# Kernel optimization log

Measured on AMD Instinct MI355X. Metric: run time of the kernel, lower is better.

The kernel has to match this reference:

```python
"""Two layers of a hybrid diffusion / flow-matching backbone over latent tokens with an un-noised context prefix.

Each layer: adaLN-modulated RMSNorm -> ONE combined input projection whose columns are partitioned into
three parallel head groups (differential attention | FNet Fourier mixing | Conformer convolution module) ->
concatenation over head groups -> ONE output projection -> gated residual; then adaLN-modulated RMSNorm ->
SwiGLU FFN -> gated residual. Context tokens use the same weights, are modulated by c_ctx, and read only
context tokens; latent queries attend in one softmax to all latent keys plus all context keys.

Inputs: x (BATCH, SEQ, D_MODEL), c (BATCH, D_MODEL), ctx (BATCH, CTX_LEN, D_MODEL), c_ctx (D_MODEL,),
plus per-layer parameters stacked along a leading DEPTH axis.
Output: latent stream (BATCH, SEQ, D_MODEL) after the final RMSNorm.
"""
import math
import jax
import jax.numpy as jnp
from jax import lax

D_MODEL = 1024
BATCH = 8
SEQ = 2048
DEPTH = 2

GRID_W = 64
CTX_LEN = 256

ATTN_QK_DIM = 64
ATTN_V_DIM = 2 * ATTN_QK_DIM
ATTN_WIDTH = D_MODEL // 2
ATTN_HEADS = ATTN_WIDTH // ATTN_V_DIM
QK_WIDTH = ATTN_HEADS * ATTN_QK_DIM
FOURIER_WIDTH = D_MODEL // 4
FOURIER_GROUPS = 4
FOURIER_GROUP_DIM = FOURIER_WIDTH // FOURIER_GROUPS
CONV_WIDTH = D_MODEL // 4
CONV_GROUPS = 4
CONV_GROUP_DIM = CONV_WIDTH // CONV_GROUPS
CONV_K = 31
MIX_WIDTH = ATTN_WIDTH + FOURIER_WIDTH + CONV_WIDTH
IN_WIDTH = 4 * QK_WIDTH + ATTN_WIDTH + FOURIER_WIDTH + 2 * CONV_WIDTH
D_FF = -(-8 * D_MODEL // (3 * 256)) * 256
Q_BLOCK = 128
ROPE_BASE = 10000.0
EPS = 1e-6


def rms_norm(x, g):
    xf = x.astype(jnp.float32)
    y = xf * lax.rsqrt(jnp.mean(xf * xf, axis=-1, keepdims=True) + EPS)
    return (y * g.astype(jnp.float32)).astype(x.dtype)


def axial_rope_tables(rows):
    row = jnp.repeat(jnp.arange(rows, dtype=jnp.float32), GRID_W)
    col = jnp.tile(jnp.arange(GRID_W, dtype=jnp.float32), rows)
    n_freq = ATTN_QK_DIM // 4
    inv_freq = ROPE_BASE ** (-jnp.arange(n_freq, dtype=jnp.float32) / n_freq)
    ang = jnp.concatenate([row[:, None] * inv_freq, col[:, None] * inv_freq], axis=-1)
    return jnp.cos(ang), jnp.sin(ang)


def apply_axial_rope(x, cos, sin):
    b, n, h, d = x.shape
    xr = x.reshape(b, n, h, 2, 2, d // 4)
    x1, x2 = xr[..., 0, :], xr[..., 1, :]
    cs = cos.reshape(1, n, 1, 2, d // 4).astype(x.dtype)
    sn = sin.reshape(1, n, 1, 2, d // 4).astype(x.dtype)
    out = jnp.stack([x1 * cs - x2 * sn, x2 * cs + x1 * sn], axis=-2)
    return out.reshape(b, n, h, d)


def diff_attention(q1, q2, k1, k2, v, lam):
    scale = ATTN_QK_DIM ** -0.5
    s1 = jnp.einsum('bhqd,bhkd->bhqk', q1, k1, preferred_element_type=jnp.float32) * scale
    s2 = jnp.einsum('bhqd,bhkd->bhqk', q2, k2, preferred_element_type=jnp.float32) * scale
    p = jax.nn.softmax(s1, axis=-1) - lam * jax.nn.softmax(s2, axis=-1)
    return jnp.einsum('bhqk,bhkv->bhqv', p.astype(v.dtype), v)


def blocked_diff_attention(q1, q2, k1, k2, v, lam):
    b, h, n, dk = q1.shape
    nblk = n // Q_BLOCK
    def to_blocks(q):
        return q.reshape(b, h, nblk, Q_BLOCK, dk).transpose(2, 0, 1, 3, 4)
    out = lax.map(lambda qs: diff_attention(qs[0], qs[1], k1, k2, v, lam), (to_blocks(q1), to_blocks(q2)))
    return out.transpose(1, 2, 0, 3, 4).reshape(b, h, n, ATTN_V_DIM)


def fourier_mix(u, w_f):
    b, n, _ = u.shape
    ug = u.astype(jnp.float32).reshape(b, n, FOURIER_GROUPS, FOURIER_GROUP_DIM)
    f = jnp.fft.fftn(ug, axes=(1, 3), norm='ortho').real.astype(u.dtype)
    y = jnp.einsum('bngc,gcd->bngd', f, w_f)
    return y.reshape(b, n, FOURIER_WIDTH)


def conformer_conv(u, conv_w, conv_b, ln_g, ln_b, w_pw2):
    b, n, _ = u.shape
    a, gate = jnp.split(u, 2, axis=-1)
    z = a * jax.nn.sigmoid(gate)
    z = lax.conv_general_dilated(z, conv_w[:, None, :].astype(z.dtype), window_strides=(1,),
                                 padding=[(CONV_K // 2, CONV_K // 2)],
                                 dimension_numbers=('NWC', 'WIO', 'NWC'),
                                 feature_group_count=CONV_WIDTH) + conv_b
    zf = z.astype(jnp.float32).reshape(b, n, CONV_GROUPS, CONV_GROUP_DIM)
    mu = jnp.mean(zf, axis=-1, keepdims=True)
    var = jnp.mean(jnp.square(zf - mu), axis=-1, keepdims=True)
    zn = ((zf - mu) * lax.rsqrt(var + EPS)).reshape(b, n, CONV_WIDTH)
    zn = zn * ln_g.astype(jnp.float32) + ln_b.astype(jnp.float32)
    return jax.nn.silu(zn).astype(u.dtype) @ w_pw2


def hybrid_mixer(h_lat, h_ctx, cos, sin, w_in, lq1, lk1, lq2, lk2, subln_g, w_fourier,
                 conv_w, conv_b, ln_g, ln_b, w_conv_out, w_out, layer_idx, need_ctx_out):
    lam_init = 0.8 - 0.6 * math.exp(-0.3 * layer_idx)
    lam = (jnp.exp(jnp.sum(lq1.astype(jnp.float32) * lk1.astype(jnp.float32)))
           - jnp.exp(jnp.sum(lq2.astype(jnp.float32) * lk2.astype(jnp.float32))) + lam_init)
    split_at = (QK_WIDTH, 2 * QK_WIDTH, 3 * QK_WIDTH, 4 * QK_WIDTH, 4 * QK_WIDTH + ATTN_WIDTH,
                4 * QK_WIDTH + ATTN_WIDTH + FOURIER_WIDTH)

    def project(h):
        return jnp.split(h @ w_in, split_at, axis=-1)

    def heads(t, dh):
        b, n, _ = t.shape
        return t.reshape(b, n, ATTN_HEADS, dh)

    def plain(t, dh):
        return heads(t, dh).transpose(0, 2, 1, 3)

    def rope(t):
        return apply_axial_rope(heads(t, ATTN_QK_DIM), cos, sin).transpose(0, 2, 1, 3)

    q1l, q2l, k1l, k2l, vl, ufl, ucl = project(h_lat)
    q1c, q2c, k1c, k2c, vc, ufc, ucc = project(h_ctx)
    k1_ctx, k2_ctx, v_ctx = plain(k1c, ATTN_QK_DIM), plain(k2c, ATTN_QK_DIM), plain(vc, ATTN_V_DIM)
    k1_all = jnp.concatenate([k1_ctx, rope(k1l)], axis=2)
    k2_all = jnp.concatenate([k2_ctx, rope(k2l)], axis=2)
    v_all = jnp.concatenate([v_ctx, plain(vl, ATTN_V_DIM)], axis=2)
    o_lat = blocked_diff_attention(rope(q1l), rope(q2l), k1_all, k2_all, v_all, lam)

    def finish(o_attn, uf, uc):
        o = rms_norm(o_attn, subln_g) * (1.0 - lam_init)
        b, h, n, dv = o.shape
        o = o.transpose(0, 2, 1, 3).reshape(b, n, h * dv)
        yf = fourier_mix(uf, w_fourier)
        yc = conformer_conv(uc, conv_w, conv_b, ln_g, ln_b, w_conv_out)
        return jnp.concatenate([o, yf, yc], axis=-1) @ w_out

    y_lat = finish(o_lat, ufl, ucl)
    y_ctx = None
    if need_ctx_out:
        o_ctx = diff_attention(plain(q1c, ATTN_QK_DIM), plain(q2c, ATTN_QK_DIM), k1_ctx, k2_ctx, v_ctx, lam)
        y_ctx = finish(o_ctx, ufc, ucc)
    return y_lat, y_ctx


def swiglu(h, w1, w3, w2):
    return (jax.nn.silu(h @ w1) * (h @ w3)) @ w2


def setup_inputs(seed: int = 0) -> dict:
    key = jax.random.key(seed)
    ks = jax.random.split(key, 25)
    f32 = jnp.float32
    D = D_MODEL

    def nrm(k, shape, s):
        return jax.random.normal(k, shape, f32) * s

    return {
        'x': nrm(ks[0], (BATCH, SEQ, D), 1.0),
        'c': nrm(ks[1], (BATCH, D), 1.0),
        'ctx': nrm(ks[2], (BATCH, CTX_LEN, D), 1.0),
        'c_ctx': nrm(ks[3], (D,), 1.0),
        'w_ada': nrm(ks[4], (DEPTH, D, 6 * D), 0.5 * D ** -0.5),
        'b_ada': nrm(ks[5], (DEPTH, 6 * D), 0.02),
        'norm1_g': 1.0 + nrm(ks[6], (DEPTH, D), 0.05),
        'norm2_g': 1.0 + nrm(ks[7], (DEPTH, D), 0.05),
        'w_in': nrm(ks[8], (DEPTH, D, IN_WIDTH), D ** -0.5),
        'lam_q1': nrm(ks[9], (DEPTH, ATTN_QK_DIM), 0.1),
        'lam_k1': nrm(ks[10], (DEPTH, ATTN_QK_DIM), 0.1),
        'lam_q2': nrm(ks[11], (DEPTH, ATTN_QK_DIM), 0.1),
        'lam_k2': nrm(ks[12], (DEPTH, ATTN_QK_DIM), 0.1),
        'subln_g': 1.0 + nrm(ks[13], (DEPTH, ATTN_V_DIM), 0.05),
        'w_fourier': nrm(ks[14], (DEPTH, FOURIER_GROUPS, FOURIER_GROUP_DIM, FOURIER_GROUP_DIM), FOURIER_GROUP_DIM ** -0.5),
        'conv_w': nrm(ks[15], (DEPTH, CONV_K, CONV_WIDTH), CONV_K ** -0.5),
        'conv_b': nrm(ks[16], (DEPTH, CONV_WIDTH), 0.02),
        'conv_ln_g': 1.0 + nrm(ks[17], (DEPTH, CONV_WIDTH), 0.05),
        'conv_ln_b': nrm(ks[18], (DEPTH, CONV_WIDTH), 0.02),
        'w_conv_out': nrm(ks[19], (DEPTH, CONV_WIDTH, CONV_WIDTH), CONV_WIDTH ** -0.5),
        'w_out': nrm(ks[20], (DEPTH, MIX_WIDTH, D), MIX_WIDTH ** -0.5),
        'w_ffn1': nrm(ks[21], (DEPTH, D, D_FF), D ** -0.5),
        'w_ffn3': nrm(ks[22], (DEPTH, D, D_FF), D ** -0.5),
        'w_ffn2': nrm(ks[23], (DEPTH, D_FF, D), D_FF ** -0.5),
        'final_g': 1.0 + nrm(ks[24], (D,), 0.05),
    }


def reference(x, c, ctx, c_ctx, w_ada, b_ada, norm1_g, norm2_g, w_in, lam_q1, lam_k1, lam_q2, lam_k2,
              subln_g, w_fourier, conv_w, conv_b, conv_ln_g, conv_ln_b, w_conv_out, w_out,
              w_ffn1, w_ffn3, w_ffn2, final_g):
    n_lat = x.shape[1]
    rows = n_lat // GRID_W
    cos, sin = axial_rope_tables(rows)
    for l in range(DEPTH):
        last = l == DEPTH - 1
        mod_lat = (jax.nn.silu(c) @ w_ada[l] + b_ada[l])[:, None, :]
        mod_ctx = (jax.nn.silu(c_ctx) @ w_ada[l] + b_ada[l])[None, None, :]
        sh1, sc1, g1, sh2, sc2, g2 = jnp.split(mod_lat, 6, axis=-1)
        csh1, csc1, cg1, csh2, csc2, cg2 = jnp.split(mod_ctx, 6, axis=-1)
        h_lat = rms_norm(x, norm1_g[l]) * (1.0 + sc1) + sh1
        h_ctx = rms_norm(ctx, norm1_g[l]) * (1.0 + csc1) + csh1
        y_lat, y_ctx = hybrid_mixer(h_lat, h_ctx, cos, sin, w_in[l], lam_q1[l], lam_k1[l], lam_q2[l], lam_k2[l],
                                    subln_g[l], w_fourier[l], conv_w[l], conv_b[l], conv_ln_g[l], conv_ln_b[l],
                                    w_conv_out[l], w_out[l], l, not last)
        x = x + g1 * y_lat
        h_lat = rms_norm(x, norm2_g[l]) * (1.0 + sc2) + sh2
        x = x + g2 * swiglu(h_lat, w_ffn1[l], w_ffn3[l], w_ffn2[l])
        if not last:
            ctx = ctx + cg1 * y_ctx
            h_ctx = rms_norm(ctx, norm2_g[l]) * (1.0 + csc2) + csh2
            ctx = ctx + cg2 * swiglu(h_ctx, w_ffn1[l], w_ffn3[l], w_ffn2[l])
    return rms_norm(x, final_g)
```

## Files before the change

kernel.hip:

```cpp
#include <hip/hip_runtime.h>
#include <hip/hip_cooperative_groups.h>
#include <cstdint>
#include <cstdio>
namespace cg = cooperative_groups;
#ifndef PROBE
#define PROBE 0
#endif

#define LAS __attribute__((address_space(3)))
typedef unsigned short bf16_t;
typedef short bf16x8 __attribute__((ext_vector_type(8)));
typedef float f32x4 __attribute__((ext_vector_type(4)));
typedef float f32x16 __attribute__((ext_vector_type(16)));
typedef unsigned u32x4 __attribute__((ext_vector_type(4)));
typedef unsigned u32x2 __attribute__((ext_vector_type(2)));

constexpr int NB = 8, SEQ = 2048, DM = 1024, CTXL = 256, NLAT = NB * SEQ, NCTX = NB * CTXL, MTOT = NLAT + NCTX;
constexpr int INW = 2560, INW_SRC = 2304, DFF = 2816, N13 = 2 * DFF, KCAT = CTXL + SEQ;
constexpr float EPSV = 1e-6f;
constexpr float QSCALE = 0.125f * 1.4426950408889634f;
constexpr int LDS_BYTES = 147456;
constexpr int XCD_BAR_WORDS_C = 3456;

constexpr size_t MiB = 1u << 20;
constexpr size_t WS_WIN = 0, WS_WOUT = 10 * MiB, WS_W13 = 14 * MiB, WS_W2 = 36 * MiB, WS_WSM = 47 * MiB, WS_DFTL = 48 * MiB, WS_DFTC = 64 * MiB;
constexpr size_t WS_MOD = 64 * MiB + 256 * 1024, WS_ROPE = 64 * MiB + 768 * 1024, WS_XCTX = 65 * MiB, WS_H = 73 * MiB, WS_R = 109 * MiB;
constexpr size_t WS_Q1 = WS_R, WS_Q2 = WS_R + 9 * MiB, WS_K1 = WS_R + 18 * MiB, WS_K2 = WS_R + 27 * MiB, WS_VT = WS_R + 36 * MiB, WS_TTL = WS_R + 54 * MiB,
                 WS_TTC = WS_R + 70 * MiB, WS_UC = WS_R + 72 * MiB, WS_MIX = WS_R + 90 * MiB, WS_ACT = WS_R, WS_END = WS_R + 131 * MiB;
constexpr size_t MOD_BYTES = 2 * 9 * 6144 * 4;
constexpr int WSM_L = 256 * 512 + 256 * 256;
constexpr size_t WS_BAR = 64 * MiB + 704 * 1024, ZERO_BYTES = WS_BAR + XCD_BAR_WORDS_C * 4 - WS_MOD;

struct Params {
    const float *x, *c, *ctx, *c_ctx, *w_ada, *b_ada, *norm1_g, *norm2_g, *w_in, *lam_q1, *lam_k1, *lam_q2, *lam_k2, *subln_g, *w_fourier, *conv_w, *conv_b,
        *conv_ln_g, *conv_ln_b, *w_conv_out, *w_out, *w_ffn1, *w_ffn3, *w_ffn2, *final_g;
    float* out; unsigned char* ws;
};

__device__ __forceinline__ unsigned cvt_pk_bf16(float lo, float hi) { unsigned r; asm("v_cvt_pk_bf16_f32 %0, %1, %2" : "=v"(r) : "v"(lo), "v"(hi)); return r; }
__device__ __forceinline__ u32x2 pack4(f32x4 v) { u32x2 w; w.x = cvt_pk_bf16(v[0], v[1]); w.y = cvt_pk_bf16(v[2], v[3]); return w; }
__device__ __forceinline__ bf16_t f2bf(float v) { return (bf16_t)(cvt_pk_bf16(v, 0.f) & 0xffffu); }
__device__ __forceinline__ float wave_sum(float v) {
#pragma unroll
    for (int o = 1; o < 64; o <<= 1) v += __shfl_xor(v, o);
    return v;
}
__device__ __forceinline__ int fresh_tid() { int t = threadIdx.x; asm volatile("" : "+v"(t)); return t; }
__device__ __forceinline__ float max3f(float a, float b, float c) { float r; asm("v_max3_f32 %0, %1, %2, %3" : "=v"(r) : "v"(a), "v"(b), "v"(c)); return r; }
__device__ __forceinline__ float sigmoidf_(float v) { return __builtin_amdgcn_rcpf(1.f + __expf(-v)); }


#define XB_TMO      128
#define XB_XCNT(j)  (256  + 64 * (j))
#define XB_XSUB(j)  (1280 + 64 * (j))
#define XB_XGEN(j)  (2304 + 64 * (j))
#define XB_TOP      3328
#define XB_TOPGEN   3392
#define XCD_BAR_WORDS 3456
#define XB_SPIN_CAP (1u << 18)
__device__ __forceinline__ unsigned xb_ld(unsigned* p)              { return __hip_atomic_load(p, __ATOMIC_RELAXED, __HIP_MEMORY_SCOPE_AGENT); }
__device__ __forceinline__ unsigned xb_add(unsigned* p, unsigned v) { return __hip_atomic_fetch_add(p, v, __ATOMIC_RELAXED, __HIP_MEMORY_SCOPE_AGENT); }
__device__ __forceinline__ unsigned xb_xcc_id() { return (unsigned)__builtin_amdgcn_s_getreg((3 << 11) | 20) & 0xFu; }
#define XB_SPIN(cond, bar) do { unsigned _sp = 0; while (cond) { __builtin_amdgcn_s_sleep(1); \
    if ((++_sp & 255u) == 0u) { if (xb_ld(&(bar)[XB_TMO])) break; if (_sp > XB_SPIN_CAP) { atomicAdd(&(bar)[XB_TMO], 1u); break; } } } } while (0)
struct XcdBarrier { unsigned* bar; unsigned x; volatile LAS unsigned* st; };
__device__ __forceinline__ XcdBarrier xcd_barrier_post(unsigned* bar, volatile LAS unsigned* st) {
    XcdBarrier b; b.bar = bar; b.x = xb_xcc_id(); b.st = st;
    if (threadIdx.x == 0) (void)xb_add(&bar[XB_XCNT(b.x)], 1u);
    return b;
}
__device__ __forceinline__ void xcd_barrier_complete(unsigned* bar, unsigned x, unsigned& nloc, unsigned& nx) {
    const unsigned G = gridDim.x * gridDim.y * gridDim.z;
    unsigned sum, cnt, mine, sp = 0u;
    for (;;) {
        sum = 0u; cnt = 0u; mine = 0u;
#pragma unroll
        for (unsigned j = 0; j < 16; ++j) { const unsigned c = xb_ld(&bar[XB_XCNT(j)]); sum += c; cnt += (c > 0u) ? 1u : 0u; mine = (j == x) ? c : mine; }
        if (sum == G) break;
        __builtin_amdgcn_s_sleep(1);
        if ((++sp & 255u) == 0u) { if (xb_ld(&bar[XB_TMO])) break; if (sp > XB_SPIN_CAP) { atomicAdd(&bar[XB_TMO], 1u); break; } }
    }
    nloc = mine > 0u ? mine : 1u; nx = cnt > 0u ? cnt : 1u;
}
__device__ __forceinline__ void xcd_barrier(const XcdBarrier& b) {
    asm volatile("s_waitcnt vmcnt(0)" ::: "memory");
    __syncthreads();
    if (threadIdx.x == 0) {
        unsigned* bar = b.bar;
        __builtin_amdgcn_s_waitcnt(0);
        unsigned nloc = b.st[0], nx = b.st[1];
        if (nloc == 0u) { xcd_barrier_complete(bar, b.x, nloc, nx); b.st[0] = nloc; b.st[1] = nx; }
        const unsigned old = xb_add(&bar[XB_XSUB(b.x)], 1u);
        const unsigned gen = old / nloc;
        if (old + 1u == (gen + 1u) * nloc) {
            __builtin_amdgcn_fence(__ATOMIC_RELEASE, "agent");
            asm volatile("s_waitcnt vmcnt(0)" ::: "memory");
            const unsigned og = xb_add(&bar[XB_TOP], 1u);
            const unsigned tg = og / nx;
            if (og + 1u == (tg + 1u) * nx) xb_add(&bar[XB_TOPGEN], 1u);
            else XB_SPIN(xb_ld(&bar[XB_TOPGEN]) == tg, bar);
            __builtin_amdgcn_fence(__ATOMIC_ACQUIRE, "agent");
            xb_add(&bar[XB_XGEN(b.x)], 1u);
            asm volatile("s_waitcnt vmcnt(0)" ::: "memory");
        } else {
            XB_SPIN(xb_ld(&bar[XB_XGEN(b.x)]) == gen, bar);
            __builtin_amdgcn_fence(__ATOMIC_ACQUIRE, "agent");
            asm volatile("s_waitcnt vmcnt(0)" ::: "memory");
        }
    }
    __syncthreads();
}

namespace pg8 {
constexpr int BM = 256, BK = 64, HALF = 128, HTB = HALF * BK * 2, STAGE_BYTES = 8 * HTB, NXCD = 8, WGM = 8;
// ... 22 lines not shown

struct CtxSplitOrder {
    StaticOrder lat; int nN, ntf;
    __host__ __device__ void init(int N, int K, int G_, int c_) { lat.init(NLAT, N, G_, c_); nN = N / BM; ntf = K / BK; }
    __host__ __device__ __forceinline__ bool next(int i, Unit& u) const {
        const long L = (long)i * lat.G + lat.c;
        int pm, pn, k0 = 0, ntq = -1, fl = 0;
        if (L < lat.nwg) {
            int wgid = (int)L; { const int q = lat.nwg / NXCD, r = lat.nwg % NXCD, xcd = wgid % NXCD, off = wgid / NXCD; wgid = (xcd < r ? xcd * (q + 1) : r * (q + 1) + (xcd - r) * q) + off; }
            const int nig = WGM * lat.nN, gid = wgid / nig, fm = gid * WGM, gsz = (lat.nM - fm) < WGM ? (lat.nM - fm) : WGM;
            pm = fm + ((wgid % nig) % gsz); pn = (wgid % nig) / gsz;
        } else {
            const int s = (int)(L - lat.nwg); if (s >= (NCTX / BM) * nN * 4) return false;
            const int cu_ = s >> 2, q = s & 3, base = (ntf / 8) * 2, extra = (ntf - 4 * base) / 2;
            pm = NLAT / BM + cu_ / nN; pn = cu_ % nN; ntq = base + (q < extra ? 2 : 0); k0 = (q * base + 2 * (q < extra ? q : extra)) * BK; fl = 1 | (q << 1);
        }
        u.pm = pm; u.pn = pn; u.k0 = k0; u.nt = ntq; u.flags = fl; return true;
    }
};

template <class Epi, class Sched, bool ALIGN_EPI>
__device__ __forceinline__ void gemm_phase(LAS unsigned char* lds, const Gemm g, const Sched& S, const Epi& E) {
    const int tid = fresh_tid(), wid = __builtin_amdgcn_readfirstlane(tid >> 6), lane = tid & 63, wr = wid >> 2, wc = wid & 3, fr = lane & 15, fq = lane >> 4;
    const int K = g.K, nt = K / BK;
    unsigned voffA[2], voffB[2];
#pragma unroll
    for (int i = 0; i < 2; ++i) { int R, C; stage_rc(tid * 16 + i * 8192, R, C);
        const int Rb = Epi::PERM ? ((R & ~31) + perm32(R & 31)) : R;
        voffA[i] = (unsigned)(R * g.lda + C) * 2u; voffB[i] = (unsigned)(Rb * g.ldb + C) * 2u; }
    const size_t kstep = (size_t)(BK * 2);
    const size_t hstepA = (size_t)HALF * g.lda * 2, hstepB = (size_t)HALF * g.ldb * 2;
    const size_t tstepA = 2 * hstepA, tstepB = 2 * hstepB;
    const unsigned ldsw = (unsigned)wid * 1024u;
    const int aoff = lds_byte(wr * 64 + fr, fq * 8), boff = lds_byte(wc * 32 + fr, fq * 8);
#define PG8_SA(b, h) (((b) * 2 + (h)) * HTB)
#define PG8_SB(b, h) ((4 + (b) * 2 + (h)) * HTB)
#define PG8_STAGE(bufoff, gbase, voff) do { _Pragma("unroll") for (int _i = 0; _i < 2; ++_i) \
        __builtin_amdgcn_global_load_lds((const unsigned*)((const char*)(gbase) + (voff)[_i]), (LAS unsigned*)(lds + (bufoff) + ldsw + _i * 8192), 16, 0, 0); } while (0)
#define PG8_LDA(dst, b, h) do { _Pragma("unroll") for (int m = 0; m < 4; ++m) _Pragma("unroll") for (int k = 0; k < 2; ++k) dst[m][k] = *(const LAS bf16x8*)(lds + PG8_SA(b, h) + aoff + m * 2048 + k * 1024); } while (0)
#define PG8_LDB(dst, b, h) do { _Pragma("unroll") for (int n = 0; n < 2; ++n) _Pragma("unroll") for (int k = 0; k < 2; ++k) dst[n][k] = *(const LAS bf16x8*)(lds + PG8_SB(b, h) + boff + n * 2048 + k * 1024); } while (0)
#define PG8_MMA(ai, bj, At, Bt) do { __builtin_amdgcn_s_setprio(1); _Pragma("unroll") for (int m = 0; m < 4; ++m) _Pragma("unroll") for (int n = 0; n < 2; ++n) _Pragma("unroll") for (int k = 0; k < 2; ++k) \
        acc[ai][bj][m][n] = __builtin_amdgcn_mfma_f32_16x16x32_bf16(Bt[n][k], At[m][k], acc[ai][bj][m][n], 0, 0, 0); __builtin_amdgcn_s_setprio(0); } while (0)
#define PG8_WAIT_V(n) asm volatile("s_waitcnt vmcnt(" #n ")" ::: "memory")
#define PG8_WAIT_L(n) asm volatile("s_waitcnt lgkmcnt(" #n ")" ::: "memory")
#define PG8_BAR __builtin_amdgcn_s_barrier()
#define PG8_SCHED __builtin_amdgcn_sched_barrier(0)
    Unit cur, nxt; int ui = 0;
    if (!S.next(0, cur)) return;
    f32x4 acc[2][2][4][2];
#pragma unroll
    for (int a = 0; a < 2; ++a)
#pragma unroll
        for (int b = 0; b < 2; ++b)
#pragma unroll
            for (int m = 0; m < 4; ++m)
#pragma unroll
                for (int n = 0; n < 2; ++n) acc[a][b][m][n] = (f32x4){0.f, 0.f, 0.f, 0.f};
    bf16x8 At[4][2], B0[2][2], B1[2][2];
    const char* cA = (const char*)g.A + (size_t)cur.pm * tstepA + (size_t)cur.pn * g.a_pn_off * 2 + (size_t)cur.k0 * 2; const char* cB = (const char*)g.Bt + (size_t)cur.pn * tstepB + (size_t)cur.k0 * 2;
    PG8_STAGE(PG8_SB(0, 0), cB, voffB); PG8_STAGE(PG8_SB(0, 1), cB + hstepB, voffB); PG8_STAGE(PG8_SA(0, 0), cA, voffA); PG8_STAGE(PG8_SA(0, 1), cA + hstepA, voffA);
    if (wr == 1) PG8_BAR;
    PG8_WAIT_V(2); PG8_BAR;
    PG8_STAGE(PG8_SB(1, 0), cB + kstep, voffB); PG8_STAGE(PG8_SA(1, 0), cA + kstep, voffA); PG8_STAGE(PG8_SB(1, 1), cB + hstepB + kstep, voffB);
    PG8_WAIT_V(6); PG8_BAR;
    for (;;) {
        const bool has_next = S.next(ui + 1, nxt);
        const char* nA = has_next ? (const char*)g.A + (size_t)nxt.pm * tstepA + (size_t)nxt.pn * g.a_pn_off * 2 + (size_t)nxt.k0 * 2 : cA; const char* nB = has_next ? (const char*)g.Bt + (size_t)nxt.pn * tstepB + (size_t)nxt.k0 * 2 : cB;
        const int ntc = cur.nt < 0 ? nt : cur.nt;
        for (int t = 0; t < ntc; t += 2) {
            const bool last = (t == ntc - 2);
            const char* a1 = cA + (size_t)(t + 1) * kstep;
            const char* a2 = last ? nA : cA + (size_t)(t + 2) * kstep; const char* b2 = last ? nB : cB + (size_t)(t + 2) * kstep;
            const char* a3 = a2 + kstep; const char* b3 = b2 + kstep;
            PG8_LDB(B0, 0, 0); PG8_LDB(B1, 0, 1); PG8_SCHED; PG8_LDA(At, 0, 0); PG8_STAGE(PG8_SA(1, 1), a1 + hstepA, voffA);
            PG8_WAIT_V(8); PG8_WAIT_L(0); PG8_BAR; PG8_MMA(0, 0, At, B0); PG8_MMA(0, 1, At, B1); PG8_BAR; PG8_SCHED;
            PG8_LDA(At, 0, 1); PG8_STAGE(PG8_SB(0, 0), b2, voffB); PG8_STAGE(PG8_SB(0, 1), b2 + hstepB, voffB); PG8_STAGE(PG8_SA(0, 0), a2, voffA);
            PG8_WAIT_V(8); PG8_WAIT_L(0); PG8_BAR; PG8_MMA(1, 0, At, B0); PG8_MMA(1, 1, At, B1); PG8_BAR; PG8_SCHED;
            PG8_LDB(B0, 1, 0); PG8_LDB(B1, 1, 1); PG8_SCHED; PG8_LDA(At, 1, 0); PG8_STAGE(PG8_SA(0, 1), a2 + hstepA, voffA);
            PG8_WAIT_V(8); PG8_WAIT_L(0); PG8_BAR; PG8_MMA(0, 0, At, B0); PG8_MMA(0, 1, At, B1); PG8_BAR; PG8_SCHED;
            PG8_LDA(At, 1, 1); PG8_STAGE(PG8_SB(1, 0), b3, voffB); PG8_STAGE(PG8_SB(1, 1), b3 + hstepB, voffB); PG8_STAGE(PG8_SA(1, 0), a3, voffA);
            PG8_WAIT_V(8); PG8_WAIT_L(0); PG8_BAR; PG8_MMA(1, 0, At, B0); PG8_MMA(1, 1, At, B1); PG8_BAR; PG8_SCHED;
        }
        if constexpr (ALIGN_EPI) { if (wr == 0) PG8_BAR; }
        E(acc, cur, wr, wc, fr, fq);
        if (!has_next) break;
#pragma unroll
        for (int a = 0; a < 2; ++a)
#pragma unroll
            for (int b = 0; b < 2; ++b)
#pragma unroll
                for (int m = 0; m < 4; ++m)
#pragma unroll
                    for (int n = 0; n < 2; ++n) acc[a][b][m][n] = (f32x4){0.f, 0.f, 0.f, 0.f};
        cur = nxt; cA = nA; cB = nB; ++ui;
        if constexpr (ALIGN_EPI) { if (wr == 1) PG8_BAR; }
    }
    PG8_WAIT_V(0);
    if constexpr (!ALIGN_EPI) { if (wr == 0) PG8_BAR; }
    PG8_BAR;
#undef PG8_SA
#undef PG8_SB
#undef PG8_STAGE
#undef PG8_LDA
#undef PG8_LDB
#undef PG8_MMA
#undef PG8_WAIT_V
#undef PG8_WAIT_L
#undef PG8_BAR
#undef PG8_SCHED
}
}

typedef f32x4 Acc[2][2][4][2];

struct EpiInProj {
    static constexpr bool PERM = false;
    bf16_t *Q1, *Q2, *K1c, *K2c, *VT, *TTl, *TTc, *UC; const float* rope;
    __device__ __forceinline__ void operator()(const Acc& acc, const pg8::Unit& u, int wr, int wc, int fr, int fq) const {
        const int pn = u.pn; const bool lat = u.pm < 64;
#pragma unroll
        for (int ai = 0; ai < 2; ++ai)
#pragma unroll
            for (int m = 0; m < 4; ++m) {
                const int row = u.pm * 256 + ai * 128 + wr * 64 + m * 16 + fr;
                int b, t; if (lat) { b = row >> 11; t = row & 2047; } else { const int rc = row - NLAT; b = rc >> 8; t = rc & 255; }
                const int pos = lat ? CTXL + t : t;
                if (pn < 4) {
                    bf16_t* dst;
                    if (pn == 0) dst = Q1 + (size_t)row * 256; else if (pn == 1) dst = Q2 + (size_t)row * 256;
                    else if (pn == 2) dst = K1c + ((size_t)b * KCAT + pos) * 256; else dst = K2c + ((size_t)b * KCAT + pos) * 256;
                    const float scale = pn < 2 ? QSCALE : 1.f;
                    const int ax = fq >> 1, fh = fq & 1;
                    u32x4 w1, w2;
#pragma unroll
                    for (int bj = 0; bj < 2; ++bj) {
                        f32x4 cs = {1.f, 1.f, 1.f, 1.f}, sn = {0.f, 0.f, 0.f, 0.f};
                        if (lat) { const int pidx = ax ? (t & 63) : (t >> 6); cs = *(const f32x4*)(rope + pidx * 16 + 8 * fh + 4 * bj); sn = *(const f32x4*)(rope + 1024 + pidx * 16 + 8 * fh + 4 * bj); }
                        const f32x4 x1 = acc[ai][bj][m][0], x2 = acc[ai][bj][m][1];
                        const u32x2 p1 = pack4((x1 * cs - x2 * sn) * scale), p2 = pack4((x2 * cs + x1 * sn) * scale);
                        if (bj == 0) { w1.x = p1.x; w1.y = p1.y; w2.x = p2.x; w2.y = p2.y; } else { w1.z = p1.x; w1.w = p1.y; w2.z = p2.x; w2.w = p2.y; }
                    }
                    bf16_t* dq = dst + wc * 64 + ax * 32 + 8 * fh;
                    *(u32x4*)dq = w1; *(u32x4*)(dq + 16) = w2;
                } else if (pn < 6) {
#pragma unroll
                    for (int bj = 0; bj < 2; ++bj)
#pragma unroll
                        for (int n = 0; n < 2; ++n) {
                            bf16_t* dst = VT + ((size_t)(b * 4 + (pn - 4) * 2 + bj) * 128 + wc * 32 + n * 16 + 4 * fq) * KCAT + pos;
                            const f32x4 v = acc[ai][bj][m][n];
                            dst[0] = f2bf(v[0]); dst[KCAT] = f2bf(v[1]); dst[2 * KCAT] = f2bf(v[2]); dst[3 * KCAT] = f2bf(v[3]);
                        }
                } else if (pn < 8) {
                    const int s = pn - 6;
#pragma unroll
                    for (int bj = 0; bj < 2; ++bj)
#pragma unroll
                        for (int n = 0; n < 2; ++n) {
                            const int jf = bj * 128 + wc * 32 + n * 16 + 4 * fq;
                            const f32x4 v = acc[ai][bj][m][n];
                            if (lat) { bf16_t* dst = TTl + (((size_t)b * 256 + jf) * 2 + s) * SEQ + t; dst[0] = f2bf(v[0]); dst[2 * SEQ] = f2bf(v[1]); dst[4 * SEQ] = f2bf(v[2]); dst[6 * SEQ] = f2bf(v[3]); }
                            else { bf16_t* dst = TTc + (((size_t)b * 256 + jf) * 2 + s) * CTXL + t; dst[0] = f2bf(v[0]); dst[2 * CTXL] = f2bf(v[1]); dst[4 * CTXL] = f2bf(v[2]); dst[6 * CTXL] = f2bf(v[3]); }
                        }
                } else {
                    bf16_t* dst = UC + (size_t)row * 512 + (pn - 8) * 256 + wc * 32 + 8 * fq;
#pragma unroll
                    for (int n = 0; n < 2; ++n) { const u32x2 p0 = pack4(acc[ai][0][m][n]), p1 = pack4(acc[ai][1][m][n]); *(u32x4*)(dst + 128 * n) = (u32x4){p0.x, p0.y, p1.x, p1.y}; }
                }
            }
    }
};

struct EpiRes {
    static constexpr bool PERM = false;
    const float* xin_lat; const float* xin_ctx; float* xout_lat; float* xout_ctx; const float* mod; int goff; float* pb;
    __device__ __forceinline__ void operator()(const Acc& acc, const pg8::Unit& u, int wr, int wc, int fr, int fq) const {
        const int tile0 = u.pm * 256, colb = u.pn * 256 + wc * 32 + 4 * fq, rloc = wr * 64 + fr;
        if (u.flags & 1) {
            float* pq = pb + ((size_t)(u.flags >> 1) * NCTX + (tile0 - NLAT) + rloc) * DM + colb;
#pragma unroll
            for (int ai = 0; ai < 2; ++ai)
#pragma unroll
                for (int m = 0; m < 4; ++m)
#pragma unroll
                    for (int bj = 0; bj < 2; ++bj)
#pragma unroll
                        for (int n = 0; n < 2; ++n) *(f32x4*)(pq + (size_t)(ai * 128 + m * 16) * DM + bj * 128 + n * 16) = acc[ai][bj][m][n];
            return;
        }
        const bool lat = tile0 < NLAT;
        const float* xi = (lat ? xin_lat + (size_t)tile0 * DM : xin_ctx + (size_t)(tile0 - NLAT) * DM) + (size_t)rloc * DM + colb;
        float* xo = (lat ? xout_lat + (size_t)tile0 * DM : xout_ctx + (size_t)(tile0 - NLAT) * DM) + (size_t)rloc * DM + colb;
        const float* gp = mod + (lat ? (tile0 >> 11) : 8) * 6144 + goff + colb;
        f32x4 gt[2][2];
#pragma unroll
        for (int bj = 0; bj < 2; ++bj)
#pragma unroll
            for (int n = 0; n < 2; ++n) gt[bj][n] = *(const f32x4*)(gp + bj * 128 + n * 16);
        f32x4 xv[2][2][2];
#define ER_LOAD(buf, g_) do { const float* xp_ = xi + (size_t)(((g_) >> 2) * 128 + ((g_) & 3) * 16) * DM; \
            _Pragma("unroll") for (int bj = 0; bj < 2; ++bj) _Pragma("unroll") for (int n = 0; n < 2; ++n) xv[buf][bj][n] = *(const f32x4*)(xp_ + bj * 128 + n * 16); } while (0)
        ER_LOAD(0, 0);
#pragma unroll
        for (int g_ = 0; g_ < 8; ++g_) {
            if (g_ + 1 < 8) ER_LOAD((g_ + 1) & 1, g_ + 1);
            float* xq = xo + (size_t)((g_ >> 2) * 128 + (g_ & 3) * 16) * DM;
#pragma unroll
            for (int bj = 0; bj < 2; ++bj)
#pragma unroll
                for (int n = 0; n < 2; ++n) *(f32x4*)(xq + bj * 128 + n * 16) = xv[g_ & 1][bj][n] + gt[bj][n] * acc[g_ >> 2][bj][g_ & 3][n];
        }
#undef ER_LOAD
    }
};

struct EpiFfn13 {
    static constexpr bool PERM = false;
    bf16_t* ACT;
    __device__ __forceinline__ void operator()(const Acc& acc, const pg8::Unit& u, int wr, int wc, int fr, int fq) const {
#pragma unroll
        for (int ai = 0; ai < 2; ++ai)
#pragma unroll
            for (int m = 0; m < 4; ++m) {
                const int row = u.pm * 256 + ai * 128 + wr * 64 + m * 16 + fr;
                u32x4 w;
#pragma unroll
                for (int bj = 0; bj < 2; ++bj) {
                    const f32x4 a = acc[ai][bj][m][0], b = acc[ai][bj][m][1]; f32x4 o;
#pragma unroll
                    for (int j = 0; j < 4; ++j) o[j] = a[j] * sigmoidf_(a[j]) * b[j];
                    const u32x2 pk = pack4(o);
                    if (bj == 0) { w.x = pk.x; w.y = pk.y; } else { w.z = pk.x; w.w = pk.y; }
                }
                *(u32x4*)(ACT + (size_t)row * DFF + 128 * u.pn + 32 * wc + 8 * fq) = w;
            }
    }
};

struct EpiMix {
    static constexpr bool PERM = true;
    bf16_t* out; int pitch, col0, tok_base, tok_pn_step, col_pn_step;
    __device__ __forceinline__ void operator()(const Acc& acc, const pg8::Unit& u, int wr, int wc, int fr, int fq) const {
#pragma unroll
        for (int ai = 0; ai < 2; ++ai)
#pragma unroll
            for (int m = 0; m < 4; ++m) {
                const int row = u.pm * 256 + ai * 128 + wr * 64 + m * 16 + fr;
                bf16_t* dst = out + (size_t)(tok_base + u.pn * tok_pn_step + row) * pitch + col0 + u.pn * col_pn_step + wc * 32 + 8 * fq;
#pragma unroll
                for (int bj = 0; bj < 2; ++bj) { const u32x2 p0 = pack4(acc[ai][bj][m][0]), p1 = pack4(acc[ai][bj][m][1]); *(u32x4*)(dst + bj * 128) = (u32x4){p0.x, p0.y, p1.x, p1.y}; }
            }
    }
};

namespace att {
constexpr int VP = 144, OFF_K1 = 0, OFF_K2 = 8192, OFF_VT = 16384, BUFSZ = 16384 + 128 * VP;
struct Args { const bf16_t *Q1, *Q2, *K1c, *K2c, *VT; bf16_t* MIXA; const float* subln; float lam, omli; };

__device__ __forceinline__ void attn_unit(LAS unsigned char* lds, const Args& A, int b, int h, int qrow0, int nkt) {
    const int tid = fresh_tid(), lane = tid & 63, r32 = lane & 31, hi = lane >> 5;
    const int wid = __builtin_amdgcn_readfirstlane(tid >> 6), map = wid >> 2, qg = wid & 3;
    const bf16_t* Qm = map ? A.Q2 : A.Q1;
    bf16x8 qf[4];
    { const bf16_t* qp = Qm + (size_t)(qrow0 + qg * 32 + r32) * 256 + h * 64 + hi * 8;
#pragma unroll
      for (int d0 = 0; d0 < 4; ++d0) qf[d0] = *(const bf16x8*)(qp + d0 * 16); }
    const int key_s = tid >> 3, ch_s = tid & 7;
    const bf16_t* k1src = A.K1c + ((size_t)b * KCAT + key_s) * 256 + h * 64 + ch_s * 8;
    const bf16_t* k2src = A.K2c + ((size_t)b * KCAT + key_s) * 256 + h * 64 + ch_s * 8;
    const bf16_t* vsrc = A.VT + ((size_t)(b * 4 + h) * 128 + key_s) * KCAT + ch_s * 8;
    const int kdst = key_s * 128 + ((ch_s ^ ((key_s >> 1) & 7)) << 4), vdst = key_s * VP + 32 * (ch_s >> 1) + 8 * (ch_s & 1);
    u32x4 rk1[2], rk2[2], rv0[2], rv1[2];
#define ATT_LOAD(set, t) do { rk1[set] = *(const u32x4*)(k1src + (size_t)(t) * 64 * 256); rk2[set] = *(const u32x4*)(k2src + (size_t)(t) * 64 * 256); \
        rv0[set] = *(const u32x4*)(vsrc + (t) * 64); rv1[set] = *(const u32x4*)(vsrc + (size_t)64 * KCAT + (t) * 64); } while (0)
#define ATT_STORE(set, buf) do { LAS unsigned char* bb_ = lds + (buf) * BUFSZ; *(LAS u32x4*)(bb_ + OFF_K1 + kdst) = rk1[set]; *(LAS u32x4*)(bb_ + OFF_K2 + kdst) = rk2[set]; \
        *(LAS u32x2*)(bb_ + OFF_VT + vdst) = (u32x2){rv0[set].x, rv0[set].y}; *(LAS u32x2*)(bb_ + OFF_VT + vdst + 16) = (u32x2){rv0[set].z, rv0[set].w}; \
        *(LAS u32x2*)(bb_ + OFF_VT + 64 * VP + vdst) = (u32x2){rv1[set].x, rv1[set].y}; *(LAS u32x2*)(bb_ + OFF_VT + 64 * VP + vdst + 16) = (u32x2){rv1[set].z, rv1[set].w}; } while (0)
    constexpr float THR = 6.f;
    float mrun = 0.f, lrun = 0.f;
    f32x16 O[4];
#pragma unroll
    for (int i = 0; i < 4; ++i)
#pragma unroll
        for (int r = 0; r < 16; ++r) O[i][r] = 0.f;
    ATT_LOAD(0, 0); ATT_STORE(0, 0); __syncthreads();
    ATT_LOAD(1, 1);
    for (int t0 = 0; t0 < nkt; t0 += 2) {
#pragma unroll
      for (int tt = 0; tt < 2; ++tt) {
        const int t = t0 + tt, cur = tt;
        if (t + 2 < nkt) ATT_LOAD(tt, t + 2);
        LAS unsigned char* base = lds + cur * BUFSZ;
        LAS unsigned char* kb = base + (map ? OFF_K2 : OFF_K1) + r32 * 128;
        f32x16 s0, s1;
#pragma unroll
        for (int r = 0; r < 16; ++r) { s0[r] = -mrun; s1[r] = -mrun; }
#pragma unroll
        for (int d0 = 0; d0 < 4; ++d0) {
            const int chunk = ((2 * d0 + hi) ^ ((r32 >> 1) & 7)) << 4;
            const bf16x8 a0 = *(const LAS bf16x8*)(kb + chunk), a1 = *(const LAS bf16x8*)(kb + 32 * 128 + chunk);
            s0 = __builtin_amdgcn_mfma_f32_32x32x16_bf16(a0, qf[d0], s0, 0, 0, 0);
            s1 = __builtin_amdgcn_mfma_f32_32x32x16_bf16(a1, qf[d0], s1, 0, 0, 0);
        }
        asm volatile("s_nop 15\n\ts_nop 4" : "+v"(s0), "+v"(s1));
        LAS unsigned char* vb = base + OFF_VT + r32 * VP + 16 * hi;
        u32x4 vf[2][4];
#define ATT_LDV(slot, c) do { _Pragma("unroll") for (int dblk = 0; dblk < 4; ++dblk) { \
            vf[slot][dblk] = *(const LAS u32x4*)(vb + dblk * 32 * VP + 32 * (c)); } } while (0)
        ATT_LDV(0, 0);
        __builtin_amdgcn_sched_barrier(0);
        float rm = max3f(s0[0], s0[1], s1[0]), rm2 = max3f(s0[2], s0[3], s1[1]);
        rm = max3f(rm, s1[2], s1[3]);
#pragma unroll
        for (int r = 4; r < 16; r += 4) { rm = max3f(rm, s0[r], s0[r + 1]); rm2 = max3f(rm2, s0[r + 2], s0[r + 3]); rm = max3f(rm, s1[r], s1[r + 1]); rm2 = max3f(rm2, s1[r + 2], s1[r + 3]); }
        rm = fmaxf(rm, rm2);
        rm = fmaxf(rm, __shfl_xor(rm, 32));
        const bool need = (t == 0) || (rm > THR);
        if (__any(need)) {
            const float dlt = need ? rm : 0.f, alpha = (t == 0) ? 1.f : __builtin_amdgcn_exp2f(-dlt);
            mrun += dlt; lrun *= alpha;
            s0 = s0 - dlt; s1 = s1 - dlt;
#pragma unroll
            for (int i = 0; i < 4; ++i)
// ... 335 lines not shown
        norm_phase(xin_l, xin_c, p.norm1_g + l * DM, mod, 0, 1024, H, MTOT, l == 1 ? PB2 : nullptr, (const float*)(ws + WS_MOD) + 8 * 6144 + 5120, XC);
        GSYNC();
        for (int rep = 0; rep < (PROBE == 4 ? 2 : 1); ++rep) {
            if (rep) GSYNC();
            pg8::Gemm g{H, (const bf16_t*)(ws + WS_WIN) + (size_t)l * INW * DM, MTOT, INW, DM, DM, DM, 0};
            pg8::StaticOrder S; S.init(MTOT, INW, G, cu);
            EpiInProj E{Q1, Q2, K1c, K2c, VT, TTl, TTc, UC, rope};
            pg8::gemm_phase<EpiInProj, pg8::StaticOrder, true>(lds, g, S, E);
        }
        GSYNC();
        for (int rep = 0; rep < (PROBE == 1 ? 2 : 1); ++rep) {
            if (rep) GSYNC();
            const float li = 0.8f - 0.6f * __expf(-0.3f * (float)l);
            float lam;
            { const int lane = fresh_tid() & 63;
              const float s1 = wave_sum(p.lam_q1[l * 64 + lane] * p.lam_k1[l * 64 + lane]), s2 = wave_sum(p.lam_q2[l * 64 + lane] * p.lam_k2[l * 64 + lane]);
              lam = expf(s1) - expf(s2) + li; }
            att::Args A{Q1, Q2, K1c, K2c, VT, MIXA, p.subln_g + l * 128, lam, 1.f - li};
            const int n_att = 512 + (l == 0 ? 64 : 0);
            for (int u = cu; u < n_att; u += G) {
                if (u < 512) att::attn_unit(lds, A, u >> 6, (u >> 4) & 3, (u >> 6) * SEQ + (u & 15) * 128, 36);
                else { const int v = u - 512; att::attn_unit(lds, A, v >> 3, (v >> 1) & 3, NLAT + (v >> 3) * CTXL + (v & 1) * 128, 4); }
            }
#pragma unroll 1
            for (int hf = 0; hf < 2; ++hf) {
                pg8::Gemm g{(const bf16_t*)(ws + WS_DFTL) + hf * 2048, TTl + hf * 2048, 2048, 2048, 2048, 4096, 4096, 0};
                pg8::OffsetOrder S; S.init(2048, 2048, G, cu, 64 + 64 * hf);
                EpiMix E{FP, 512, hf * 256, 0, SEQ, 0};
                pg8::gemm_phase<EpiMix, pg8::OffsetOrder, true>(lds, g, S, E);
            }
            if (l == 0) {
#pragma unroll 1
                for (int hf = 0; hf < 2; ++hf) {
                    pg8::Gemm g{(const bf16_t*)(ws + WS_DFTC) + hf * 256, TTc + hf * 256, 256, 2048, 256, 512, 512, 0};
                    pg8::OffsetOrder S; S.init(256, 2048, G, cu, 192 + 8 * hf);
                    EpiMix E{FP, 512, hf * 256, NLAT, CTXL, 0};
                    pg8::gemm_phase<EpiMix, pg8::OffsetOrder, true>(lds, g, S, E);
                }
            }
            const int n_conv = l == 0 ? 288 : 256;
            if (G == 256) {
                const int sidx = cu < 64 ? cu : (cu >= 192 ? cu - 128 : -1);
                if (sidx >= 0) for (int it = sidx; it < n_conv; it += 128) conv_item(p, lds, l, it, UC, MIXA);
            } else for (int it = cu; it < n_conv; it += G) conv_item(p, lds, l, it, UC, MIXA);
        }
        GSYNC();
        {
            const bf16_t* wsm = (const bf16_t*)(ws + WS_WSM) + (size_t)l * WSM_L;
            {
                pg8::Gemm g{FP, wsm, mrows, 256, 512, 512, 512, 0};
                pg8::OffsetOrder S; S.init(mrows, 256, G, cu, 0);
                EpiMix E{MIXA, DM, 512, 0, 0, 0};
                pg8::gemm_phase<EpiMix, pg8::OffsetOrder, true>(lds, g, S, E);
            }
            {
                pg8::Gemm g{MIXA + 768, wsm + 256 * 512, mrows, 256, 256, DM, 256, 0};
                pg8::OffsetOrder S; S.init(mrows, 256, G, cu, 72);
                EpiMix E{MIXA, DM, 768, 0, 0, 0};
                pg8::gemm_phase<EpiMix, pg8::OffsetOrder, true>(lds, g, S, E);
            }
        }
        GSYNC();
        {
            pg8::Gemm g{MIXA, (const bf16_t*)(ws + WS_WOUT) + (size_t)l * DM * DM, mrows, DM, DM, DM, DM, 0};
            EpiRes E{xin_l, xin_c, XL, XC, mod, 2048, PB1};
            if (l == 0) { pg8::CtxSplitOrder S; S.init(DM, DM, G, cu); pg8::gemm_phase<EpiRes, pg8::CtxSplitOrder, true>(lds, g, S, E); }
            else { pg8::StaticOrder S; S.init(mrows, DM, G, cu); pg8::gemm_phase<EpiRes, pg8::StaticOrder, true>(lds, g, S, E); }
        }
        GSYNC();
        norm_phase(XL, l == 0 ? p.ctx : XC, p.norm2_g + l * DM, mod, 3072, 4096, H, mrows, l == 0 ? PB1 : nullptr, mod + 8 * 6144 + 2048, XC);
        GSYNC();
        for (int rep = 0; rep < (PROBE == 2 ? 2 : 1); ++rep) {
            if (rep) GSYNC();
            pg8::Gemm g{H, (const bf16_t*)(ws + WS_W13) + (size_t)l * N13 * DM, mrows, N13, DM, DM, DM, 0};
            pg8::StaticOrder S; S.init(mrows, N13, G, cu);
            EpiFfn13 E{ACT};
            pg8::gemm_phase<EpiFfn13, pg8::StaticOrder, true>(lds, g, S, E);
        }
        GSYNC();
        {
            pg8::Gemm g{ACT, (const bf16_t*)(ws + WS_W2) + (size_t)l * DM * DFF, mrows, DM, DFF, DFF, DFF, 0};
            EpiRes E{XL, XC, XL, XC, mod, 5120, PB2};
            if (l == 0) { pg8::CtxSplitOrder S; S.init(DM, DFF, G, cu); pg8::gemm_phase<EpiRes, pg8::CtxSplitOrder, true>(lds, g, S, E); }
            else { pg8::StaticOrder S; S.init(mrows, DM, G, cu); pg8::gemm_phase<EpiRes, pg8::StaticOrder, true>(lds, g, S, E); }
        }
        GSYNC();
    }
    {
        const int tid = fresh_tid(), lane = tid & 63, gw = blockIdx.x * 8 + (tid >> 6), NGW = gridDim.x * 8;
        f32x4 gg[4], vn[4];
#pragma unroll
        for (int j = 0; j < 4; ++j) { gg[j] = *(const f32x4*)(p.final_g + 4 * lane + 256 * j); vn[j] = *(const f32x4*)(XL + (size_t)gw * DM + 4 * lane + 256 * j); }
        for (int row = gw; row < NLAT; row += NGW) {
            float* xr = XL + (size_t)row * DM;
            f32x4 v[4]; float ss = 0.f;
#pragma unroll
            for (int j = 0; j < 4; ++j) { v[j] = vn[j]; ss += (v[j][0] * v[j][0] + v[j][1] * v[j][1]) + (v[j][2] * v[j][2] + v[j][3] * v[j][3]); }
            if (row + NGW < NLAT) {
#pragma unroll
                for (int j = 0; j < 4; ++j) vn[j] = *(const f32x4*)(xr + (size_t)NGW * DM + 4 * lane + 256 * j);
            }
            const float rstd = __builtin_amdgcn_rsqf(wave_sum(ss) * (1.f / DM) + EPSV);
#pragma unroll
            for (int j = 0; j < 4; ++j) { const int col = 4 * lane + 256 * j; *(f32x4*)(xr + col) = (v[j] * rstd) * gg[j]; }
        }
    }
}

extern "C" void kernel_launch(void* const* d_in, const int* in_sizes, int n_in, void* d_out, int out_size, void* d_ws, size_t ws_size, hipStream_t stream) {
    static int grid_blocks = 0;
    if (grid_blocks == 0) {
        if (n_in != 25 || ws_size < WS_END) { fprintf(stderr, "kernel_launch: unexpected n_in %d / ws %zu\n", n_in, ws_size); grid_blocks = -1; return; }
        int dev = 0, cus = 0, per_cu = 0;
        (void)hipGetDevice(&dev);
        (void)hipDeviceGetAttribute(&cus, hipDeviceAttributeMultiprocessorCount, dev);
        if (hipFuncSetAttribute((const void*)fwd_kernel, hipFuncAttributeMaxDynamicSharedMemorySize, LDS_BYTES) != hipSuccess) fprintf(stderr, "kernel_launch: hipFuncSetAttribute failed\n");
        if (hipOccupancyMaxActiveBlocksPerMultiprocessor(&per_cu, (const void*)fwd_kernel, 512, LDS_BYTES) != hipSuccess || per_cu < 1) { fprintf(stderr, "kernel_launch: occupancy query gave %d\n", per_cu); per_cu = 1; }
        (void)hipGetLastError();
        grid_blocks = cus * per_cu;
    }
    if (grid_blocks < 0) return;
    Params p{};
    const float** pp = (const float**)&p;
    for (int i = 0; i < 25; ++i) pp[i] = (const float*)d_in[i];
    p.out = (float*)d_out; p.ws = (unsigned char*)d_ws;
    (void)hipMemsetAsync((unsigned char*)d_ws + WS_MOD, 0, ZERO_BYTES, stream);
    void* args[] = {&p};
    hipError_t e = hipLaunchCooperativeKernel((const void*)fwd_kernel, dim3(grid_blocks), dim3(512), args, LDS_BYTES, stream);
    if (e != hipSuccess) fprintf(stderr, "cooperative launch failed: %s (grid %d)\n", hipGetErrorString(e), grid_blocks);
}
```

Measured before the change: 1.581 ms.

## Fuse final RMSNorm into last FFN2 GEMM epilogue with cross-block row-sum exchange

When the grid has 256 blocks, the last layer's FFN down-projection uses a new epilogue. It applies the gated residual, computes per-row partial sums of squares, and publishes them to global slots. It then spins on a per-row-tile counter until all four column tiles have arrived, and finally writes the normalized output directly. This removes the last grid-wide sync and the separate final RMSNorm pass over the latent stream, in exchange for inter-block spin-waiting that assumes all column tiles of a row tile are co-resident, plus a bounded timeout.

```diff
diff --git a/kernel.hip b/kernel.hip
--- a/kernel.hip
+++ b/kernel.hip
@@ -29,7 +29,7 @@
                  WS_TTC = WS_R + 70 * MiB, WS_UC = WS_R + 72 * MiB, WS_MIX = WS_R + 90 * MiB, WS_ACT = WS_R, WS_END = WS_R + 131 * MiB;
 constexpr size_t MOD_BYTES = 2 * 9 * 6144 * 4;
 constexpr int WSM_L = 256 * 512 + 256 * 256;
-constexpr size_t WS_BAR = 64 * MiB + 704 * 1024, ZERO_BYTES = WS_BAR + XCD_BAR_WORDS_C * 4 - WS_MOD;
+constexpr size_t WS_BAR = 64 * MiB + 704 * 1024, WS_PCNT = WS_BAR + 14336, ZERO_BYTES = WS_PCNT + 64 * 256 - WS_MOD;
 
 struct Params {
     const float *x, *c, *ctx, *c_ctx, *w_ada, *b_ada, *norm1_g, *norm2_g, *w_in, *lam_q1, *lam_k1, *lam_q2, *lam_k2, *subln_g, *w_fourier, *conv_w, *conv_b,
@@ -218,7 +218,7 @@
             PG8_WAIT_V(8); PG8_WAIT_L(0); PG8_BAR; PG8_MMA(1, 0, At, B0); PG8_MMA(1, 1, At, B1); PG8_BAR; PG8_SCHED;
         }
         if constexpr (ALIGN_EPI) { if (wr == 0) PG8_BAR; }
-        E(acc, cur, wr, wc, fr, fq);
+        if constexpr (!Epi::AFTER_DRAIN) E(acc, cur, wr, wc, fr, fq);
         if (!has_next) break;
 #pragma unroll
         for (int a = 0; a < 2; ++a)
@@ -234,6 +234,7 @@
     PG8_WAIT_V(0);
     if constexpr (!ALIGN_EPI) { if (wr == 0) PG8_BAR; }
     PG8_BAR;
+    if constexpr (Epi::AFTER_DRAIN) E.fused(acc, cur, wr, wc, fr, fq, lds, wid, lane);
 #undef PG8_SA
 #undef PG8_SB
 #undef PG8_STAGE
@@ -251,6 +252,7 @@
 
 struct EpiInProj {
     static constexpr bool PERM = false;
+    static constexpr bool AFTER_DRAIN = false;
     bf16_t *Q1, *Q2, *K1c, *K2c, *VT, *TTl, *TTc, *UC; const float* rope;
     __device__ __forceinline__ void operator()(const Acc& acc, const pg8::Unit& u, int wr, int wc, int fr, int fq) const {
         const int pn = u.pn; const bool lat = u.pm < 64;
@@ -309,6 +311,7 @@
 
 struct EpiRes {
     static constexpr bool PERM = false;
+    static constexpr bool AFTER_DRAIN = false;
     const float* xin_lat; const float* xin_ctx; float* xout_lat; float* xout_ctx; const float* mod; int goff; float* pb;
     __device__ __forceinline__ void operator()(const Acc& acc, const pg8::Unit& u, int wr, int wc, int fr, int fq) const {
         const int tile0 = u.pm * 256, colb = u.pn * 256 + wc * 32 + 4 * fq, rloc = wr * 64 + fr;
@@ -350,8 +353,76 @@
     }
 };
 
+struct EpiFinal {
+    static constexpr bool PERM = false;
+    static constexpr bool AFTER_DRAIN = true;
+    const float* xin; float* out; const float* mod; int goff; const float* final_g; unsigned* slots; unsigned* cnt;
+    __device__ __forceinline__ void fused(Acc& acc, const pg8::Unit& u, int wr, int wc, int fr, int fq, LAS unsigned char* lds, int wid, int lane) const {
+        const int tile0 = u.pm * 256, colb = u.pn * 256 + wc * 32 + 4 * fq, rloc = wr * 64 + fr;
+        const float* xi = xin + (size_t)(tile0 + rloc) * DM + colb;
+        float* xo = out + (size_t)(tile0 + rloc) * DM + colb;
+        const float* gp = mod + (tile0 >> 11) * 6144 + goff + colb;
+        f32x4 gt[2][2];
+#pragma unroll
+        for (int bj = 0; bj < 2; ++bj)
+#pragma unroll
+            for (int n = 0; n < 2; ++n) gt[bj][n] = *(const f32x4*)(gp + bj * 128 + n * 16);
+        f32x4 xv[2][2][2];
+#define EF_LOAD(buf, g_) do { const float* xp_ = xi + (size_t)(((g_) >> 2) * 128 + ((g_) & 3) * 16) * DM; \
+            _Pragma("unroll") for (int bj = 0; bj < 2; ++bj) _Pragma("unroll") for (int n = 0; n < 2; ++n) xv[buf][bj][n] = *(const f32x4*)(xp_ + bj * 128 + n * 16); } while (0)
+        LAS float* P = (LAS float*)lds;
+        LAS float* S = (LAS float*)(lds + 4096);
+        EF_LOAD(0, 0);
+#pragma unroll
+        for (int g_ = 0; g_ < 8; ++g_) {
+            if (g_ + 1 < 8) EF_LOAD((g_ + 1) & 1, g_ + 1);
+            float sq = 0.f;
+#pragma unroll
+            for (int bj = 0; bj < 2; ++bj)
+#pragma unroll
+                for (int n = 0; n < 2; ++n) { const f32x4 xn = xv[g_ & 1][bj][n] + gt[bj][n] * acc[g_ >> 2][bj][g_ & 3][n]; acc[g_ >> 2][bj][g_ & 3][n] = xn;
+                    sq += (xn[0] * xn[0] + xn[1] * xn[1]) + (xn[2] * xn[2] + xn[3] * xn[3]); }
+            sq += __shfl_xor(sq, 16); sq += __shfl_xor(sq, 32);
+            if (fq == 0) P[((g_ >> 2) * 128 + wr * 64 + (g_ & 3) * 16 + fr) * 4 + wc] = sq;
+        }
+#undef EF_LOAD
+        asm volatile("s_waitcnt lgkmcnt(0)" ::: "memory"); __builtin_amdgcn_s_barrier(); asm volatile("" ::: "memory");
+        const int row = wid * 32 + (lane & 31);
+        if (lane < 32) { const float tsum = (P[row * 4 + 0] + P[row * 4 + 1]) + (P[row * 4 + 2] + P[row * 4 + 3]);
+            __hip_atomic_store(slots + (size_t)(tile0 + row) * 4 + u.pn, __float_as_uint(tsum), __ATOMIC_RELAXED, __HIP_MEMORY_SCOPE_AGENT); }
+        asm volatile("s_waitcnt vmcnt(0)" ::: "memory");
+        if (lane == 0) __hip_atomic_fetch_add(cnt + 64 * u.pm, 1u, __ATOMIC_RELAXED, __HIP_MEMORY_SCOPE_AGENT);
+        if (wid == 0) {
+            unsigned sp = 0;
+            while ((unsigned)__builtin_amdgcn_readfirstlane(__hip_atomic_load(cnt + 64 * u.pm, __ATOMIC_RELAXED, __HIP_MEMORY_SCOPE_AGENT)) < 32u) { __builtin_amdgcn_s_sleep(2); if (++sp > (1u << 20)) break; }
+            __builtin_amdgcn_fence(__ATOMIC_ACQUIRE, "agent");
+        }
+        asm volatile("s_waitcnt vmcnt(0) lgkmcnt(0)" ::: "memory"); __builtin_amdgcn_s_barrier(); asm volatile("" ::: "memory");
+        if (lane < 32) { float tot = 0.f;
+#pragma unroll
+            for (int t4 = 0; t4 < 4; ++t4) tot += __uint_as_float(__hip_atomic_load(slots + (size_t)(tile0 + row) * 4 + t4, __ATOMIC_RELAXED, __HIP_MEMORY_SCOPE_AGENT));
+            S[row] = __builtin_amdgcn_rsqf(tot * (1.f / DM) + EPSV); }
+        asm volatile("s_waitcnt lgkmcnt(0)" ::: "memory"); __builtin_amdgcn_s_barrier(); asm volatile("" ::: "memory");
+        f32x4 fg[2][2];
+#pragma unroll
+        for (int bj = 0; bj < 2; ++bj)
+#pragma unroll
+            for (int n = 0; n < 2; ++n) fg[bj][n] = *(const f32x4*)(final_g + colb + bj * 128 + n * 16);
+#pragma unroll
+        for (int g_ = 0; g_ < 8; ++g_) {
+            const float rs = S[(g_ >> 2) * 128 + wr * 64 + (g_ & 3) * 16 + fr];
+            float* xq = xo + (size_t)((g_ >> 2) * 128 + (g_ & 3) * 16) * DM;
+#pragma unroll
+            for (int bj = 0; bj < 2; ++bj)
+#pragma unroll
+                for (int n = 0; n < 2; ++n) *(f32x4*)(xq + bj * 128 + n * 16) = (acc[g_ >> 2][bj][g_ & 3][n] * rs) * fg[bj][n];
+        }
+    }
+};
+
 struct EpiFfn13 {
     static constexpr bool PERM = false;
+    static constexpr bool AFTER_DRAIN = false;
     bf16_t* ACT;
     __device__ __forceinline__ void operator()(const Acc& acc, const pg8::Unit& u, int wr, int wc, int fr, int fq) const {
 #pragma unroll
@@ -375,6 +446,7 @@
 
 struct EpiMix {
     static constexpr bool PERM = true;
+    static constexpr bool AFTER_DRAIN = false;
     bf16_t* out; int pitch, col0, tok_base, tok_pn_step, col_pn_step;
     __device__ __forceinline__ void operator()(const Acc& acc, const pg8::Unit& u, int wr, int wc, int fr, int fq) const {
 #pragma unroll
@@ -876,11 +948,16 @@
             pg8::Gemm g{ACT, (const bf16_t*)(ws + WS_W2) + (size_t)l * DM * DFF, mrows, DM, DFF, DFF, DFF, 0};
             EpiRes E{XL, XC, XL, XC, mod, 5120, PB2};
             if (l == 0) { pg8::CtxSplitOrder S; S.init(DM, DFF, G, cu); pg8::gemm_phase<EpiRes, pg8::CtxSplitOrder, true>(lds, g, S, E); }
+            else if (G == 256) {
+                pg8::StaticOrder S; S.init(mrows, DM, G, cu);
+                EpiFinal EF{XL, XL, mod, 5120, p.final_g, (unsigned*)(ws + WS_H), (unsigned*)(ws + WS_PCNT)};
+                pg8::gemm_phase<EpiFinal, pg8::StaticOrder, true>(lds, g, S, EF);
+            }
             else { pg8::StaticOrder S; S.init(mrows, DM, G, cu); pg8::gemm_phase<EpiRes, pg8::StaticOrder, true>(lds, g, S, E); }
         }
-        GSYNC();
-    }
-    {
+        if (!(l == 1 && G == 256)) GSYNC();
+    }
+    if (G != 256) {
         const int tid = fresh_tid(), lane = tid & 63, gw = blockIdx.x * 8 + (tid >> 6), NGW = gridDim.x * 8;
         f32x4 gg[4], vn[4];
 #pragma unroll
```

After: 1.556 ms. No clear change (-1.6%).
